# Kernel tuning notes

Measured on AMD Instinct MI355X. Metric: run time of the kernel, lower is better.

## Reference

```python
"""Hybrid streaming encoder: one inference step of DEPTH parallel-head-group layers for two request groups.

Each layer: pre-RMSNorm -> ONE combined input projection whose columns are split between
  mixer A: stick-breaking attention (8 heads x 64, QK-norm, no softmax, no positions, strictly causal), and
  mixer B: causal spatial gating unit (4 channel groups x 128, 128x128 lower-triangular position mixing per group
           inside 128-aligned position chunks),
each branch multiplied by its own SiLU gate path, outputs concatenated (512 + 512) -> ONE output projection -> residual add,
then the per-layer input embedding p[i] (256 -> D_MODEL) gated by sigmoid(RMSNorm(residual) W_g) is added to the residual.

Inputs:
  x_prompt (BATCH, SEQ, D_MODEL), x_sample (DEC_BATCH, DEC_SEQ, D_MODEL)
  cache_k, cache_v (DEPTH, DEC_BATCH, PAST_LEN, SB_HEADS, SB_HEAD_DIM): QK-normed keys / values of the cached frames
  p_prompt (DEPTH, BATCH, SEQ, 256), p_sample (DEPTH, DEC_BATCH, DEC_SEQ, 256)
  weights with a leading DEPTH axis.
Returns the tuple
  (y_prompt (BATCH, SEQ, D_MODEL),
   y_sample (DEC_BATCH, DEC_SEQ, D_MODEL),
   k_prompt (DEPTH, BATCH, SEQ, SB_HEADS, SB_HEAD_DIM),  v_prompt (same),
   k_sample (DEPTH, DEC_BATCH, DEC_SEQ, SB_HEADS, SB_HEAD_DIM), v_sample (same),
   sgu_v_sample (DEPTH, DEC_BATCH, DEC_SEQ, SGU_GROUPS, SGU_GROUP_W))
"""
import jax
import jax.numpy as jnp
from jax import lax

D_MODEL = 1024
BATCH = 2
SEQ = 8192
DEPTH = 1
DEC_BATCH = 8
DEC_SEQ = 16
PAST_LEN = 1024

PLE_DIM = 256
SB_HEADS = 8
SB_HEAD_DIM = 64
SB_WIDTH = SB_HEADS * SB_HEAD_DIM
SGU_GROUPS = 4
SGU_GROUP_W = 128
SGU_WIDTH = SGU_GROUPS * SGU_GROUP_W
SGU_CHUNK = 128
MIX_WIDTH = SB_WIDTH + SGU_WIDTH
IN_WIDTH = 4 * SB_WIDTH + 3 * SGU_WIDTH
SPLITS = (SB_WIDTH, 2 * SB_WIDTH, 3 * SB_WIDTH, 4 * SB_WIDTH,
          4 * SB_WIDTH + SGU_WIDTH, 4 * SB_WIDTH + 2 * SGU_WIDTH)
Q_BLOCK = 128
EPS = 1e-6


def rmsnorm(x, g):
    xf = x.astype(jnp.float32)
    y = xf * lax.rsqrt(jnp.mean(xf * xf, axis=-1, keepdims=True) + EPS)
    return (y * g.astype(jnp.float32)).astype(x.dtype)


def sb_attend(q, k, v, q_pos, k_pos):
    z = jnp.einsum('bqhd,bkhd->bhqk', q.astype(jnp.float32), k.astype(jnp.float32)) * (SB_HEAD_DIM ** -0.5)
    visible = (k_pos[None, :] < q_pos[:, None])[None, None]
    log_keep = jnp.where(visible, jax.nn.log_sigmoid(-z), 0.0)
    log_after = lax.cumsum(log_keep, axis=3, reverse=True) - log_keep
    weights = jnp.where(visible, jnp.exp(jax.nn.log_sigmoid(z) + log_after), 0.0)
    return jnp.einsum('bhqk,bkhd->bqhd', weights, v.astype(jnp.float32))


def sb_prompt(q, k, v):
    b, t = q.shape[0], q.shape[1]
    nb = t // Q_BLOCK
    qb = q.reshape(b, nb, Q_BLOCK, SB_HEADS, SB_HEAD_DIM).transpose(1, 0, 2, 3, 4)
    k_pos = jnp.arange(t)

    def block(args):
        q_blk, i = args
        return sb_attend(q_blk, k, v, i * Q_BLOCK + jnp.arange(Q_BLOCK), k_pos)

    out = lax.map(block, (qb, jnp.arange(nb)))
    return out.transpose(1, 0, 2, 3, 4).reshape(b, t, SB_HEADS, SB_HEAD_DIM)


def mixer_inputs(x, norm_g, w_in, q_norm_g, k_norm_g, sgu_norm_g):
    b, t = x.shape[0], x.shape[1]
    z = rmsnorm(x, norm_g) @ w_in
    q, k, v, g_sb, u, vs, g_sgu = jnp.split(z, SPLITS, axis=-1)
    q = rmsnorm(q.reshape(b, t, SB_HEADS, SB_HEAD_DIM), q_norm_g)
    k = rmsnorm(k.reshape(b, t, SB_HEADS, SB_HEAD_DIM), k_norm_g)
    v = v.reshape(b, t, SB_HEADS, SB_HEAD_DIM)
    u = jax.nn.gelu(u)
    vs = rmsnorm(jax.nn.gelu(vs).reshape(b, t, SGU_GROUPS, SGU_GROUP_W), sgu_norm_g)
    return q, k, v, g_sb, u, vs, g_sgu


def causal_spatial(sgu_w):
    mask = jnp.tril(jnp.ones((SGU_CHUNK, SGU_CHUNK), dtype=bool))
    return jnp.where(mask, sgu_w, 0.0).astype(jnp.float32)


def sgu_prompt(vs, sgu_w, sgu_b):
    b, t = vs.shape[0], vs.shape[1]
    n = t // SGU_CHUNK
    vc = vs.reshape(b, n, SGU_CHUNK, SGU_GROUPS, SGU_GROUP_W).astype(jnp.float32)
    s = jnp.einsum('gts,bnsgc->bntgc', causal_spatial(sgu_w), vc) \
        + sgu_b.T.astype(jnp.float32)[None, None, :, :, None]
    return s.reshape(b, t, SGU_WIDTH)


def sgu_sample(vs, sgu_w, sgu_b):
    b, t = vs.shape[0], vs.shape[1]
    w = causal_spatial(sgu_w)[:, :t, :t]
    s = jnp.einsum('gts,bsgc->btgc', w, vs.astype(jnp.float32)) \
        + sgu_b[:, :t].T.astype(jnp.float32)[None, :, :, None]
    return s.reshape(b, t, SGU_WIDTH)


def mixer_output(x, o_sb, g_sb, u, s, g_sgu, w_out, p, ple_norm_g, w_ple_gate, w_ple_proj):
    b, t = x.shape[0], x.shape[1]
    o = jnp.concatenate([
        o_sb.reshape(b, t, SB_WIDTH) * jax.nn.silu(g_sb.astype(jnp.float32)),
        u.astype(jnp.float32) * s * jax.nn.silu(g_sgu.astype(jnp.float32)),
    ], axis=-1).astype(x.dtype)
    h = x + o @ w_out
    gate = jax.nn.sigmoid(rmsnorm(h, ple_norm_g) @ w_ple_gate)
    return h + gate * (p @ w_ple_proj)


def setup_inputs(seed: int = 0) -> dict:
    key = jax.random.key(seed)
    ks = jax.random.split(key, 20)
    f32 = jnp.float32
    nrm = lambda k, shape: jax.random.normal(k, shape, f32)
    return {
        'x_prompt': nrm(ks[0], (BATCH, SEQ, D_MODEL)),
        'x_sample': nrm(ks[1], (DEC_BATCH, DEC_SEQ, D_MODEL)),
        'cache_k': nrm(ks[2], (DEPTH, DEC_BATCH, PAST_LEN, SB_HEADS, SB_HEAD_DIM)),
        'cache_v': nrm(ks[3], (DEPTH, DEC_BATCH, PAST_LEN, SB_HEADS, SB_HEAD_DIM)),
        'p_prompt': nrm(ks[4], (DEPTH, BATCH, SEQ, PLE_DIM)),
        'p_sample': nrm(ks[5], (DEPTH, DEC_BATCH, DEC_SEQ, PLE_DIM)),
        'norm_g': 1.0 + 0.02 * nrm(ks[6], (DEPTH, D_MODEL)),
        'w_in': nrm(ks[7], (DEPTH, D_MODEL, IN_WIDTH)) * D_MODEL ** -0.5,
        'q_norm_g': 1.0 + 0.02 * nrm(ks[8], (DEPTH, SB_HEAD_DIM)),
        'k_norm_g': 1.0 + 0.02 * nrm(ks[9], (DEPTH, SB_HEAD_DIM)),
        'sgu_norm_g': 1.0 + 0.02 * nrm(ks[10], (DEPTH, SGU_GROUPS, SGU_GROUP_W)),
        'sgu_w': nrm(ks[11], (DEPTH, SGU_GROUPS, SGU_CHUNK, SGU_CHUNK)) * SGU_CHUNK ** -0.5,
        'sgu_b': 1.0 + 0.02 * nrm(ks[12], (DEPTH, SGU_GROUPS, SGU_CHUNK)),
        'w_out': nrm(ks[13], (DEPTH, MIX_WIDTH, D_MODEL)) * MIX_WIDTH ** -0.5,
        'ple_norm_g': 1.0 + 0.02 * nrm(ks[14], (DEPTH, D_MODEL)),
        'w_ple_gate': nrm(ks[15], (DEPTH, D_MODEL, D_MODEL)) * D_MODEL ** -0.5,
        'w_ple_proj': nrm(ks[16], (DEPTH, PLE_DIM, D_MODEL)) * PLE_DIM ** -0.5,
    }


def reference(x_prompt, x_sample, cache_k, cache_v, p_prompt, p_sample, norm_g, w_in, q_norm_g,
              k_norm_g, sgu_norm_g, sgu_w, sgu_b, w_out, ple_norm_g, w_ple_gate, w_ple_proj):
    past = cache_k.shape[2]
    t_s = x_sample.shape[1]
    q_pos_s = past + jnp.arange(t_s)
    k_pos_s = jnp.arange(past + t_s)
    x_p, x_s = x_prompt, x_sample
    k_p_rows, v_p_rows, k_s_rows, v_s_rows, sgu_s_rows = [], [], [], [], []
    for l in range(DEPTH):
        q, k, v, g_sb, u, vs, g_sgu = mixer_inputs(x_p, norm_g[l], w_in[l], q_norm_g[l], k_norm_g[l], sgu_norm_g[l])
        o_sb = sb_prompt(q, k, v)
        s = sgu_prompt(vs, sgu_w[l], sgu_b[l])
        x_p = mixer_output(x_p, o_sb, g_sb, u, s, g_sgu, w_out[l], p_prompt[l],
                           ple_norm_g[l], w_ple_gate[l], w_ple_proj[l])
        k_p_rows.append(k)
        v_p_rows.append(v)
        q, k, v, g_sb, u, vs, g_sgu = mixer_inputs(x_s, norm_g[l], w_in[l], q_norm_g[l], k_norm_g[l], sgu_norm_g[l])
        k_all = jnp.concatenate([cache_k[l].astype(k.dtype), k], axis=1)
        v_all = jnp.concatenate([cache_v[l].astype(v.dtype), v], axis=1)
        o_sb = sb_attend(q, k_all, v_all, q_pos_s, k_pos_s)
        s = sgu_sample(vs, sgu_w[l], sgu_b[l])
        x_s = mixer_output(x_s, o_sb, g_sb, u, s, g_sgu, w_out[l], p_sample[l],
                           ple_norm_g[l], w_ple_gate[l], w_ple_proj[l])
        k_s_rows.append(k)
        v_s_rows.append(v)
        sgu_s_rows.append(vs)
    k_prompt = jnp.stack(k_p_rows)
    v_prompt = jnp.stack(v_p_rows)
    k_sample = jnp.stack(k_s_rows)
    v_sample = jnp.stack(v_s_rows)
    sgu_v_sample = jnp.stack(sgu_s_rows)
    return (x_p, x_s, k_prompt, v_prompt, k_sample, v_sample, sgu_v_sample)
```

## Files before the change

### kernel.hip

```cpp
#include <hip/hip_runtime.h>
#include <hip/hip_cooperative_groups.h>
#include <cstdio>
#include <cstdint>
namespace cg = cooperative_groups;

#ifndef PH_MASK
#define PH_MASK 31
#endif
#define PH_ON(k) (((PH_MASK) >> (k)) & 1)
#ifndef N_LAUNCH
#define N_LAUNCH 1
#endif

#define LAS __attribute__((address_space(3)))
#define UNROLL _Pragma("unroll")
typedef unsigned short bf16_t;
typedef short bf16x8 __attribute__((ext_vector_type(8)));
typedef float f32x4 __attribute__((ext_vector_type(4)));
typedef float f32x2 __attribute__((ext_vector_type(2)));
typedef float f32x16 __attribute__((ext_vector_type(16)));
typedef unsigned u32x4 __attribute__((ext_vector_type(4)));
typedef unsigned u32x2 __attribute__((ext_vector_type(2)));
typedef __bf16 bf2_t __attribute__((ext_vector_type(2)));

constexpr int MP = 16384, MS = 128, MT = MP + MS, MPAD = 65 * 256, INW = 3584;
constexpr float EPS = 1e-6f, QSCALE = 0.125f * 1.4426950408889634f;
constexpr size_t OFF_KP = (size_t)MT * 1024, OFF_VP = OFF_KP + (size_t)MP * 512, OFF_KS = OFF_VP + (size_t)MP * 512,
                 OFF_VS = OFF_KS + (size_t)MS * 512, OFF_SV = OFF_VS + (size_t)MS * 512;
constexpr size_t SZ_ACT = (size_t)MPAD * 1024 * 2, SZ_H = (size_t)MT * 512 * 2;
constexpr int SKEYS = 1040;
constexpr size_t SZ_KV = (size_t)MP * 512 * 2 + ((size_t)64 * SKEYS + 16) * 64 * 2;
constexpr size_t WS_XN = 0, WS_PB = WS_XN + SZ_ACT, WS_WIN = WS_PB + (size_t)MPAD * 256 * 2, WS_WOUT = WS_WIN + (size_t)INW * 1024 * 2,
                 WS_WG = WS_WOUT + 1024 * 1024 * 2, WS_WP = WS_WG + 1024 * 1024 * 2, WS_WSG = WS_WP + 1024 * 256 * 2,
                 WS_Q = WS_WSG + 4 * 128 * 128 * 2, WS_K = WS_Q + SZ_H, WS_V = WS_K + SZ_KV, WS_SG = WS_V + SZ_KV, WS_GU = WS_SG + SZ_H,
                 WS_VS = WS_GU + SZ_H, WS_SGG = WS_VS + SZ_H, WS_O = WS_SGG + SZ_H, WS_SSQ = WS_O + SZ_ACT,
                 WS_SSQS = WS_SSQ + (size_t)MPAD * 16 * 4, WS_BAR = WS_SSQS + 128 * 64 * 4, WS_XSC = WS_BAR + 16384, WS_END = WS_XSC + (size_t)MPAD * 4;
constexpr size_t WS_HB = WS_XN;
constexpr size_t WS_PP = WS_Q;
constexpr int STAGE_BYTES_C = 131072, XCH_BYTES = 8192, LDS_BYTES = STAGE_BYTES_C + XCH_BYTES + 16;

struct Params {
    const float *x_p, *x_s, *cache_k, *cache_v, *p_p, *p_s, *norm_g, *w_in, *q_g, *k_g, *sgu_g, *sgu_w, *sgu_b, *w_out, *ple_g, *w_gate, *w_proj;
    float* out; unsigned char* ws;
    int ph_lo, ph_hi;
};

__device__ __forceinline__ unsigned pk2(float a, float b) { f32x2 v = {a, b}; return __builtin_bit_cast(unsigned, __builtin_convertvector(v, bf2_t)); }
__device__ __forceinline__ float bflo(unsigned w) { return __uint_as_float(w << 16); }
__device__ __forceinline__ float bfhi(unsigned w) { return __uint_as_float(w & 0xffff0000u); }
__device__ __forceinline__ float sigmoid_f(float x) { return __builtin_amdgcn_rcpf(1.f + __expf(-x)); }
__device__ __forceinline__ float silu_f(float x) { return x * sigmoid_f(x); }
__device__ __forceinline__ float gelu_f(float x) { const float y = 1.5957691216f * (x + 0.044715f * x * x * x); return x * sigmoid_f(y); }
__device__ __forceinline__ float gelu_silu_f(float u, float g) {
    constexpr float L2E = 1.4426950408889634f, C1 = -1.5957691216f * L2E, C2 = C1 * 0.044715f;
    const float ea = __builtin_amdgcn_exp2f(u * (C1 + C2 * (u * u))), eb = __builtin_amdgcn_exp2f(g * (-L2E));
    return (u * g) * __builtin_amdgcn_rcpf((1.f + ea) * (1.f + eb));
}
__device__ __forceinline__ float dot4(f32x4 a) { return (a.x * a.x + a.y * a.y) + (a.z * a.z + a.w * a.w); }
__device__ __forceinline__ float wave_sum(float v) {
    UNROLL for (int o = 1; o < 64; o <<= 1) v += __shfl_xor(v, o);
    return v;
}
__device__ __forceinline__ u32x4 pack8(f32x4 a, f32x4 b) { u32x4 w; w.x = pk2(a.x, a.y); w.y = pk2(a.z, a.w); w.z = pk2(b.x, b.y); w.w = pk2(b.z, b.w); return w; }
__device__ __forceinline__ u32x2 pack4(f32x4 a) { u32x2 w; w.x = pk2(a.x, a.y); w.y = pk2(a.z, a.w); return w; }
template <bool KV>
__device__ __forceinline__ size_t tokhead_idx(int r, int head) {
    if (r < MP) return (size_t)((r >> 13) * 8 + head) * 8192 + (r & 8191);
    const int bh = ((r - MP) >> 4) * 8 + head, t = (r - MP) & 15;
    return (size_t)MP * 8 + (KV ? ((size_t)bh * SKEYS + 1024 + t) : ((size_t)bh * 16 + t));
}

#define XB_TMO      128
#define XB_XCNT(j)  (256  + 64 * (j))
#define XB_XSUB(j)  (1280 + 64 * (j))
#define XB_XGEN(j)  (2304 + 64 * (j))
#define XB_TOP      3328
#define XB_TOPGEN   3392
#define XCD_BAR_WORDS 3456
#define XB_SPIN_CAP (1u << 18)
__device__ __forceinline__ unsigned xb_ld(unsigned* p)              { return __hip_atomic_load(p, __ATOMIC_RELAXED, __HIP_MEMORY_SCOPE_AGENT); }
__device__ __forceinline__ unsigned xb_add(unsigned* p, unsigned v) { return __hip_atomic_fetch_add(p, v, __ATOMIC_RELAXED, __HIP_MEMORY_SCOPE_AGENT); }
__device__ __forceinline__ unsigned xb_xcc_id() { return (unsigned)__builtin_amdgcn_s_getreg((3 << 11) | 20) & 0xFu; }
#define XB_SPIN(cond, bar) do { unsigned _sp = 0; while (cond) { __builtin_amdgcn_s_sleep(1); \
    if ((++_sp & 255u) == 0u) { if (xb_ld(&(bar)[XB_TMO])) break; if (_sp > XB_SPIN_CAP) { atomicAdd(&(bar)[XB_TMO], 1u); break; } } } } while (0)
struct XcdBarrier { unsigned* bar; unsigned x; volatile LAS unsigned* st; };
__device__ __forceinline__ XcdBarrier xcd_barrier_post(unsigned* bar, volatile LAS unsigned* st) {
    XcdBarrier b; b.bar = bar; b.x = xb_xcc_id(); b.st = st;
    if (threadIdx.x == 0) (void)xb_add(&bar[XB_XCNT(b.x)], 1u);
    return b;
}
__device__ __forceinline__ void xcd_barrier_complete(unsigned* bar, unsigned x, unsigned& nloc, unsigned& nx) {
    const unsigned G = gridDim.x * gridDim.y * gridDim.z;
    unsigned sum, cnt, mine, sp = 0u;
    for (;;) {
        sum = 0u; cnt = 0u; mine = 0u;
        UNROLL for (unsigned j = 0; j < 16; ++j) { const unsigned c = xb_ld(&bar[XB_XCNT(j)]); sum += c; cnt += (c > 0u) ? 1u : 0u; mine = (j == x) ? c : mine; }
        if (sum == G) break;
        __builtin_amdgcn_s_sleep(1);
        if ((++sp & 255u) == 0u) { if (xb_ld(&bar[XB_TMO])) break; if (sp > XB_SPIN_CAP) { atomicAdd(&bar[XB_TMO], 1u); break; } }
    }
    nloc = mine > 0u ? mine : 1u; nx = cnt > 0u ? cnt : 1u;
}
__device__ __forceinline__ void xcd_barrier(const XcdBarrier& b) {
    asm volatile("s_waitcnt vmcnt(0)" ::: "memory");
    __syncthreads();
    if (threadIdx.x == 0) {
        unsigned* bar = b.bar;
        __builtin_amdgcn_s_waitcnt(0);
        unsigned nloc = b.st[0], nx = b.st[1];
        if (nloc == 0u) { xcd_barrier_complete(bar, b.x, nloc, nx); b.st[0] = nloc; b.st[1] = nx; }
        const unsigned old = xb_add(&bar[XB_XSUB(b.x)], 1u);
        const unsigned gen = old / nloc;
        if (old + 1u == (gen + 1u) * nloc) {
            __builtin_amdgcn_fence(__ATOMIC_RELEASE, "agent");
            asm volatile("s_waitcnt vmcnt(0)" ::: "memory");
            const unsigned og = xb_add(&bar[XB_TOP], 1u);
            const unsigned tg = og / nx;
            if (og + 1u == (tg + 1u) * nx) xb_add(&bar[XB_TOPGEN], 1u);
            else XB_SPIN(xb_ld(&bar[XB_TOPGEN]) == tg, bar);
            __builtin_amdgcn_fence(__ATOMIC_ACQUIRE, "agent");
            xb_add(&bar[XB_XGEN(b.x)], 1u);
            asm volatile("s_waitcnt vmcnt(0)" ::: "memory");
        } else {
            XB_SPIN(xb_ld(&bar[XB_XGEN(b.x)]) == gen, bar);
            __builtin_amdgcn_fence(__ATOMIC_ACQUIRE, "agent");
            asm volatile("s_waitcnt vmcnt(0)" ::: "memory");
        }
    }
    __syncthreads();
}

namespace pg8 {
constexpr int BM = 256, BK = 64, HALF = 128, HTB = HALF * BK * 2, STAGE_BYTES = 8 * HTB, NXCD = 8, WGM = 8;
__host__ __device__ __forceinline__ int lds_byte(int r, int c) { const int st = (r >> 4) * 2 + (c >> 5), rr = r & 15, cc = c & 31, ob = rr * 64 + cc * 2; return st * 1024 + (ob ^ (((ob >> 9) & 1) << 5)); }
__host__ __device__ __forceinline__ void stage_rc(int b, int& R, int& C) { const int st = b / 1024, sb = b % 1024, swz = sb ^ (((sb >> 9) & 1) << 5); R = (st >> 1) * 16 + swz / 64; C = (st & 1) * 32 + (swz % 64) / 2; }
__host__ __device__ __forceinline__ int perm32(int rho) { const int n = rho >> 4, i = rho & 15; return 8 * (i >> 2) + 4 * n + (i & 3); }
struct Unit { int pm, pn; };
struct Gemm { const bf16_t* A; const bf16_t* Bt; int M, N, K; };
struct StaticOrder {
    int nM, nN, nwg, G, c;
    __device__ void init(int M, int N, int G_, int c_) { nM = M / BM; nN = N / BM; nwg = nM * nN; G = G_; c = c_; }
    __device__ bool next(int i, Unit& u) const {
        const long L = (long)i * G + c; if (L >= nwg) return false;
        int wgid = (int)L; { const int q = nwg / NXCD, r = nwg % NXCD, xcd = wgid % NXCD, off = wgid / NXCD; wgid = (xcd < r ? xcd * (q + 1) : r * (q + 1) + (xcd - r) * q) + off; }
        const int nig = WGM * nN, gid = wgid / nig, fm = gid * WGM, gsz = (nM - fm) < WGM ? (nM - fm) : WGM;
        u.pm = fm + ((wgid % nig) % gsz); u.pn = (wgid % nig) / gsz; return true;
    }
};

template <class Epi, class Sched, bool SP2 = false>
__device__ __forceinline__ void gemm_phase(LAS unsigned char* lds, const Gemm g, const Sched& S, const Epi& E) {
    int tid = threadIdx.x; asm volatile("" : "+v"(tid));
    const int wid = __builtin_amdgcn_readfirstlane(tid >> 6), lane = tid & 63, wr = wid >> 2, wc = wid & 3, fr = lane & 15, fq = lane >> 4;
    const int K = g.K, nt = K / BK;
    unsigned voffA[2], voffB[2];
    UNROLL for (int i = 0; i < 2; ++i) { int R, C; stage_rc(tid * 16 + i * 8192, R, C); const int Rb = Epi::PERM ? ((R & ~31) + perm32(R & 31)) : R;
        voffA[i] = (unsigned)(R * K + C) * 2u; voffB[i] = (unsigned)(Rb * K + C) * 2u; }
    const size_t kstep = (size_t)(BK * 2);
    const size_t hstep = (size_t)HALF * K * 2;
    const size_t tstep = 2 * hstep;
    const unsigned ldsw = (unsigned)wid * 1024u;
    const int aoff = lds_byte(wr * 64 + fr, fq * 8), boff = lds_byte(wc * 32 + fr, fq * 8);
#define PG8_SA(b, h) (((b) * 2 + (h)) * HTB)
#define PG8_SB(b, h) ((4 + (b) * 2 + (h)) * HTB)
#define PG8_STAGE(bufoff, gbase, voff) do { _Pragma("unroll") for (int _i = 0; _i < 2; ++_i) \
        __builtin_amdgcn_global_load_lds((const unsigned*)((const char*)(gbase) + (voff)[_i]), (LAS unsigned*)(lds + (bufoff) + ldsw + _i * 8192), 16, 0, 0); } while (0)
#define PG8_LDA(dst, b, h) do { _Pragma("unroll") for (int m = 0; m < 4; ++m) _Pragma("unroll") for (int k = 0; k < 2; ++k) dst[m][k] = *(const LAS bf16x8*)(lds + PG8_SA(b, h) + aoff + m * 2048 + k * 1024); } while (0)
#define PG8_LDB(dst, b, h) do { _Pragma("unroll") for (int n = 0; n < 2; ++n) _Pragma("unroll") for (int k = 0; k < 2; ++k) dst[n][k] = *(const LAS bf16x8*)(lds + PG8_SB(b, h) + boff + n * 2048 + k * 1024); } while (0)
#define PG8_MMA(ai, bj, At, Bt) do { __builtin_amdgcn_s_setprio(1); _Pragma("unroll") for (int m = 0; m < 4; ++m) _Pragma("unroll") for (int n = 0; n < 2; ++n) _Pragma("unroll") for (int k = 0; k < 2; ++k) \
        acc[ai][bj][m][n] = __builtin_amdgcn_mfma_f32_16x16x32_bf16(Bt[n][k], At[m][k], acc[ai][bj][m][n], 0, 0, 0); __builtin_amdgcn_s_setprio(0); } while (0)
#define PG8_WAIT_V(n) asm volatile("s_waitcnt vmcnt(" #n ")" ::: "memory")
#define PG8_WAIT_L(n) asm volatile("s_waitcnt lgkmcnt(" #n ")" ::: "memory")
#define PG8_BAR __builtin_amdgcn_s_barrier()
#define PG8_SCHED __builtin_amdgcn_sched_barrier(0)
    Unit cur, nxt; int ui = 0;
    if (!S.next(0, cur)) return;
    f32x4 acc[2][2][4][2];
    UNROLL for (int a = 0; a < 2; ++a) UNROLL for (int b = 0; b < 2; ++b) UNROLL for (int m = 0; m < 4; ++m) UNROLL for (int n = 0; n < 2; ++n) acc[a][b][m][n] = (f32x4){0.f, 0.f, 0.f, 0.f};
    bf16x8 At[4][2], B0[2][2], B1[2][2];
    const char* cA = (const char*)g.A + (size_t)cur.pm * tstep; const char* cB = (const char*)g.Bt + (size_t)cur.pn * tstep;
    if constexpr (SP2) {
        PG8_STAGE(PG8_SB(0, 0), cB, voffB); PG8_STAGE(PG8_SB(0, 1), cB + hstep, voffB); PG8_STAGE(PG8_SA(0, 0), cA, voffA); PG8_STAGE(PG8_SA(0, 1), cA + hstep, voffA);
        if (wr == 1) PG8_BAR;
        PG8_WAIT_V(2); PG8_BAR;
        PG8_STAGE(PG8_SB(1, 0), cB + kstep, voffB); PG8_STAGE(PG8_SA(1, 0), cA + kstep, voffA); PG8_STAGE(PG8_SB(1, 1), cB + hstep + kstep, voffB);
        PG8_WAIT_V(6); PG8_BAR;
    } else {
    PG8_STAGE(PG8_SB(0, 0), cB, voffB); PG8_STAGE(PG8_SA(0, 0), cA, voffA); PG8_STAGE(PG8_SB(0, 1), cB + hstep, voffB); PG8_STAGE(PG8_SA(0, 1), cA + hstep, voffA);
    if (wr == 1) PG8_BAR;
    PG8_WAIT_V(4); PG8_BAR;
    PG8_STAGE(PG8_SB(1, 0), cB + kstep, voffB); PG8_STAGE(PG8_SA(1, 0), cA + kstep, voffA); PG8_STAGE(PG8_SB(1, 1), cB + hstep + kstep, voffB);
    PG8_WAIT_V(6); PG8_BAR;
    }
    for (;;) {
        const bool has_next = S.next(ui + 1, nxt);
        const char* nA = has_next ? (const char*)g.A + (size_t)nxt.pm * tstep : cA; const char* nB = has_next ? (const char*)g.Bt + (size_t)nxt.pn * tstep : cB;
        for (int t = 0; t < nt; t += 2) {
            const bool last = (t == nt - 2);
            const char* a1 = cA + (size_t)(t + 1) * kstep;
            const char* a2 = last ? nA : cA + (size_t)(t + 2) * kstep; const char* b2 = last ? nB : cB + (size_t)(t + 2) * kstep;
            const char* a3 = a2 + kstep; const char* b3 = b2 + kstep;
            if constexpr (SP2) {
// ... 38 lines not shown
#undef PG8_LDA
#undef PG8_LDB
#undef PG8_MMA
#undef PG8_WAIT_V
#undef PG8_WAIT_L
#undef PG8_BAR
#undef PG8_SCHED
}
}
using pg8::Unit;

#define XCH_BARRIER() do { asm volatile("s_waitcnt lgkmcnt(0)" ::: "memory"); __builtin_amdgcn_s_barrier(); asm volatile("" ::: "memory"); } while (0)

struct Epi1 {
    static constexpr bool PERM = true;
    unsigned char* ws; float* out; const float* qg; const float* kg; const float* sg; LAS float* xch;
    template <int TYPE>
    __device__ __forceinline__ void body(f32x4 (&acc)[2][2][4][2], const Unit& u, int wr, int wc, int fr, int fq) const {
        constexpr bool norm64 = TYPE < 2, norm128 = TYPE == 5, headlay = TYPE <= 2;
        const int half = u.pn & 1;
        const int rb = u.pm * 256 + wr * 64 + fr, lrow = wr * 64 + fr;
        if (norm64 || norm128) {
            UNROLL for (int ai = 0; ai < 2; ++ai) UNROLL for (int m = 0; m < 4; ++m) UNROLL for (int bj = 0; bj < 2; ++bj) {
                f32x4 t0 = acc[ai][bj][m][0], t1 = acc[ai][bj][m][1];
                if (TYPE == 5) { UNROLL for (int j = 0; j < 4; ++j) { t0[j] = gelu_f(t0[j]); t1[j] = gelu_f(t1[j]); } }
                float s = dot4(t0) + dot4(t1);
                asm volatile("" : "+v"(s));
                s += __shfl_xor(s, 16); s += __shfl_xor(s, 32);
                if (fq == 0) xch[((ai * 128 + m * 16 + lrow) * 4 + wc) * 2 + bj] = s;
            }
            XCH_BARRIER();
        }
        constexpr size_t bbase = TYPE == 0 ? WS_Q : TYPE == 1 ? WS_K : TYPE == 2 ? WS_V : TYPE == 3 ? WS_SG : TYPE == 4 ? WS_GU : TYPE == 5 ? WS_VS : WS_SGG;
        bf16_t* bdst = (bf16_t*)(ws + bbase);
        UNROLL for (int bj = 0; bj < 2; ++bj) {
            const int col = half * 256 + bj * 128 + wc * 32 + 8 * fq;
            f32x4 g0 = (f32x4){1.f, 1.f, 1.f, 1.f}, g1 = g0;
            if (norm64 || norm128) {
                const float* gp = (TYPE == 0 ? qg : (TYPE == 1 ? kg : sg)) + (norm128 ? col : (col & 63));
                g0 = *(const f32x4*)gp; g1 = *(const f32x4*)(gp + 4);
                if (TYPE == 0) { g0 = g0 * QSCALE; g1 = g1 * QSCALE; }
            }
            UNROLL for (int ai = 0; ai < 2; ++ai) UNROLL for (int m = 0; m < 4; ++m) {
                const int r = rb + ai * 128 + m * 16;
                if (r < MT) {
                    f32x4 v0 = acc[ai][bj][m][0], v1 = acc[ai][bj][m][1];
                    if (norm64) { const LAS float* xp = xch + ((ai * 128 + m * 16 + lrow) * 4 + (wc & 2)) * 2 + bj; const float rstd = rsqrtf((xp[0] + xp[2]) * (1.f / 64.f) + EPS); v0 = v0 * rstd * g0; v1 = v1 * rstd * g1; }
                    if (TYPE == 5) { asm volatile("" : "+v"(v0), "+v"(v1));
                        UNROLL for (int j = 0; j < 4; ++j) { v0[j] = gelu_f(v0[j]); v1[j] = gelu_f(v1[j]); } }
                    if (norm128) { const LAS float* xp = xch + ((ai * 128 + m * 16 + lrow) * 4) * 2 + bj; const float rstd = rsqrtf(((xp[0] + xp[2]) + (xp[4] + xp[6])) * (1.f / 128.f) + EPS); v0 = v0 * rstd * g0; v1 = v1 * rstd * g1; }
                    if (TYPE == 4) { UNROLL for (int j = 0; j < 4; ++j) { v0[j] = gelu_f(v0[j]); v1[j] = gelu_f(v1[j]); } }
                    if (TYPE == 3 || TYPE == 6) { UNROLL for (int j = 0; j < 4; ++j) { v0[j] = silu_f(v0[j]); v1[j] = silu_f(v1[j]); } }
                    if (TYPE == 2 && r < MP) {
                        const bf16x8 av = __builtin_bit_cast(bf16x8, pack8(v0, v1));
                        const int r16 = r - fr;
                        bf16_t* vtb = bdst + (size_t)((r16 >> 13) * 8 + (col >> 6)) * (8192 * 64) + (size_t)((r16 & 8191) >> 5) * 2048 + (size_t)(((wc & 1) * 2 + ((r16 >> 4) & 1)) * 512);
                        UNROLL for (int sel = 0; sel < 2; ++sel) {
                            bf16x8 bsel; UNROLL for (int e = 0; e < 8; ++e) bsel[e] = (8 * fq + e == 16 * sel + fr) ? (short)0x3F80 : (short)0;
                            const f32x4 dv = __builtin_amdgcn_mfma_f32_16x16x32_bf16(av, bsel, (f32x4){0.f, 0.f, 0.f, 0.f}, 0, 0, 0);
                            *(u32x2*)(vtb + (size_t)((16 * sel + fr + 32 * (fq & 1)) * 8 + (fq >> 1) * 4)) = pack4(dv);
                        }
                    } else {
                    const size_t bo = headlay ? (tokhead_idx<(TYPE == 1 || TYPE == 2)>(r, col >> 6) * 64 + (col & 63)) : ((size_t)r * 512 + col);
                    *(u32x4*)(bdst + bo) = pack8(v0, v1);
                    }
                    if (TYPE == 1 || TYPE == 2) {
                        float* fo = out + (r < MP ? (TYPE == 1 ? OFF_KP : OFF_VP) + (size_t)r * 512 : (TYPE == 1 ? OFF_KS : OFF_VS) + (size_t)(r - MP) * 512) + col;
                        __builtin_nontemporal_store(v0, (f32x4*)fo); __builtin_nontemporal_store(v1, (f32x4*)(fo + 4));
                    }
                    if (TYPE == 5) { if (r >= MP) { float* fo = out + OFF_SV + (size_t)(r - MP) * 512 + col; *(f32x4*)fo = v0; *(f32x4*)(fo + 4) = v1; } }
                }
                asm volatile("" ::: "memory");
            }
        }
    }
    __device__ __forceinline__ void body_ug(f32x4 (&acc)[2][2][4][2], const Unit& u, int wr, int wc, int fr, int fq) const {
        const int g = u.pn < 10 ? u.pn - 8 : u.pn - 10;
        const int rb = u.pm * 256 + wr * 64 + fr, col = g * 128 + wc * 32 + 8 * fq;
        bf16_t* bdst = (bf16_t*)(ws + WS_GU);
        UNROLL for (int ai = 0; ai < 2; ++ai) UNROLL for (int m = 0; m < 4; ++m) {
            const int r = rb + ai * 128 + m * 16;
            if (r < MT) {
                f32x4 v0, v1;
                UNROLL for (int j = 0; j < 4; ++j) { v0[j] = gelu_silu_f(acc[ai][0][m][0][j], acc[ai][1][m][0][j]); v1[j] = gelu_silu_f(acc[ai][0][m][1][j], acc[ai][1][m][1][j]); }
                *(u32x4*)(bdst + (size_t)r * 512 + col) = pack8(v0, v1);
            }
            asm volatile("" ::: "memory");
        }
    }
    __device__ __forceinline__ void operator()(f32x4 (&acc)[2][2][4][2], const Unit& u, int wr, int wc, int fr, int fq) const {
        asm volatile("" : "+v"(fr), "+v"(fq));
        switch (u.pn >> 1) {
            case 0: body<0>(acc, u, wr, wc, fr, fq); break;
            case 1: body<1>(acc, u, wr, wc, fr, fq); break;
            case 2: body<2>(acc, u, wr, wc, fr, fq); break;
            case 3: body<3>(acc, u, wr, wc, fr, fq); break;
            case 5: body<5>(acc, u, wr, wc, fr, fq); break;
            default: body_ug(acc, u, wr, wc, fr, fq); break;
        }
    }
};

struct Epi3 {
    static constexpr bool PERM = true;
    unsigned char* ws; float* out; const float* x_p; const float* x_s;
    struct X2 { u32x4 w[2][2]; float sc[2]; };
    __device__ __forceinline__ void load2(X2& X, int rb, int cb, int i0) const {
        const bf16_t* xn = (const bf16_t*)(ws + WS_XN); const float* xsc = (const float*)(ws + WS_XSC);
        UNROLL for (int k = 0; k < 2; ++k) { const int r = rb + ((i0 + k) >> 2) * 128 + ((i0 + k) & 3) * 16;
            X.sc[k] = xsc[r];
            UNROLL for (int bj = 0; bj < 2; ++bj) X.w[k][bj] = *(const u32x4*)(xn + (size_t)r * 1024 + cb + bj * 128); }
    }
    __device__ __forceinline__ void proc2(const X2& X, f32x4 (&acc)[2][2][4][2], const Unit& u, int rb, int cb, int wc, int fq, int i0) const {
        bf16_t* hb = (bf16_t*)(ws + WS_HB); float* ssq = (float*)(ws + WS_SSQ);
        UNROLL for (int k = 0; k < 2; ++k) {
            const int ai = (i0 + k) >> 2, m = (i0 + k) & 3, r = rb + ai * 128 + m * 16;
            const float sc = X.sc[k];
            float s = 0.f;
            UNROLL for (int bj = 0; bj < 2; ++bj) {
                const u32x4 w = X.w[k][bj];
                const f32x4 x0 = (f32x4){bflo(w.x), bfhi(w.x), bflo(w.y), bfhi(w.y)} * sc, x1 = (f32x4){bflo(w.z), bfhi(w.z), bflo(w.w), bfhi(w.w)} * sc;
                const f32x4 h0 = x0 + acc[ai][bj][m][0], h1 = x1 + acc[ai][bj][m][1];
                *(u32x4*)(hb + (size_t)r * 1024 + cb + bj * 128) = pack8(h0, h1);
                s += dot4(h0) + dot4(h1);
            }
            s += __shfl_xor(s, 16); s += __shfl_xor(s, 32);
            if (fq == 0) ssq[(size_t)r * 16 + u.pn * 4 + wc] = s;
        }
    }
    __device__ __forceinline__ void operator()(f32x4 (&acc)[2][2][4][2], const Unit& u, int wr, int wc, int fr, int fq) const {
        asm volatile("" : "+v"(fr), "+v"(fq));
        const int rb = u.pm * 256 + wr * 64 + fr, cb = u.pn * 256 + wc * 32 + 8 * fq;
        X2 xa, xb;
        load2(xa, rb, cb, 0); load2(xb, rb, cb, 2); asm volatile("" ::: "memory");
        proc2(xa, acc, u, rb, cb, wc, fq, 0); load2(xa, rb, cb, 4); asm volatile("" ::: "memory");
        proc2(xb, acc, u, rb, cb, wc, fq, 2); load2(xb, rb, cb, 6); asm volatile("" ::: "memory");
        proc2(xa, acc, u, rb, cb, wc, fq, 4);
        proc2(xb, acc, u, rb, cb, wc, fq, 6);
    }
};
struct EpiPP {
    static constexpr bool PERM = true;
    unsigned char* ws;
    __device__ __forceinline__ void operator()(f32x4 (&acc)[2][2][4][2], const Unit& u, int wr, int wc, int fr, int fq) const {
        const int rb = u.pm * 256 + wr * 64 + fr, cb = u.pn * 256 + wc * 32 + 8 * fq;
        bf16_t* pp = (bf16_t*)(ws + WS_PP);
        UNROLL for (int ai = 0; ai < 2; ++ai) UNROLL for (int m = 0; m < 4; ++m) {
            const int r = rb + ai * 128 + m * 16;
            if (r < MT) { UNROLL for (int bj = 0; bj < 2; ++bj) *(u32x4*)(pp + (size_t)r * 1024 + cb + bj * 128) = pack8(acc[ai][bj][m][0], acc[ai][bj][m][1]); }
        }
    }
};
struct Epi4 {
    static constexpr bool PERM = true;
    unsigned char* ws; float* out;
    struct Row { f32x4 pt; u32x4 hw[2], pw[2]; };
    __device__ __forceinline__ void load1(Row& R, int rb, int cb, int fq, int i) const {
        const bf16_t* pp = (const bf16_t*)(ws + WS_PP); const bf16_t* hb = (const bf16_t*)(ws + WS_HB); const float* ssq = (const float*)(ws + WS_SSQ);
        const int r = rb + (i >> 2) * 128 + (i & 3) * 16;
        R.pt = *(const f32x4*)(ssq + (size_t)r * 16 + 4 * fq);
        UNROLL for (int bj = 0; bj < 2; ++bj) { const size_t o = (size_t)r * 1024 + cb + bj * 128; R.hw[bj] = *(const u32x4*)(hb + o); R.pw[bj] = *(const u32x4*)(pp + o); }
    }
    __device__ __forceinline__ void proc1(const Row& R, f32x4 (&acc)[2][2][4][2], int rb, int cb, int i) const {
        const int ai = i >> 2, m = i & 3, r = rb + ai * 128 + m * 16;
        float t = (R.pt.x + R.pt.y) + (R.pt.z + R.pt.w);
        t += __shfl_xor(t, 16); t += __shfl_xor(t, 32);
        const float rstd = rsqrtf(t * (1.f / 1024.f) + EPS);
// ... 326 lines not shown
    UNROLL for (int tt = 0; tt < NB; ++tt) bias[tt] = P.sgu_b[g * 128 + 32 * tt + tl];
    u32x2 uu[4];
    { const size_t row = (size_t)(r0 + (SAMPLE ? (tl & 15) : tl));
      UNROLL for (int p = 0; p < 2; ++p) ld_group_pair(gub + row * 512 + ch0 + 16 * p, hh, true, uu[2 * p], uu[2 * p + 1]); }
    bf16x8 af[NB][2];
    UNROLL for (int kb = 0; kb < NB; ++kb) {
        f32x16 t = MFMA32(vr[kb][0], I0, zero16()); t = MFMA32(vr[kb][1], I1, t);
        af[kb][0] = packv(t, 0); af[kb][1] = packv(t, 1);
    }
    UNROLL for (int tt = 0; tt < NB; ++tt) {
        u32x2 un[4];
        if (tt + 1 < NB) { const size_t row = (size_t)(r0 + 32 * (tt + 1) + tl);
            UNROLL for (int p = 0; p < 2; ++p) ld_group_pair(gub + row * 512 + ch0 + 16 * p, hh, true, un[2 * p], un[2 * p + 1]); }
        f32x16 acc = zero16();
        UNROLL for (int kb = 0; kb <= tt; ++kb) UNROLL for (int c2 = 0; c2 < 2; ++c2) acc = MFMA32(af[kb][c2], wf[tt * (tt + 1) / 2 + kb][c2], acc);
        {
            const size_t row = (size_t)(r0 + (SAMPLE ? (tl & 15) : (32 * tt + tl)));
            UNROLL for (int p = 0; p < 2; ++p) {
                u32x2 oo[2];
                UNROLL for (int h2 = 0; h2 < 2; ++h2) { const int q = 2 * p + h2;
                    oo[h2].x = pk2(bflo(uu[q].x) * (acc[4 * q] + bias[tt]), bfhi(uu[q].x) * (acc[4 * q + 1] + bias[tt]));
                    oo[h2].y = pk2(bflo(uu[q].y) * (acc[4 * q + 2] + bias[tt]), bfhi(uu[q].y) * (acc[4 * q + 3] + bias[tt])); }
                st_group_pair(ob + row * 1024 + 512 + ch0 + 16 * p, hh, ok, oo[0], oo[1]);
            }
        }
        if (tt + 1 < NB) { UNROLL for (int q = 0; q < 4; ++q) uu[q] = un[q]; }
    }
}

__device__ __forceinline__ void phase2(const Params& P) {
    int tid = threadIdx.x; asm volatile("" : "+v"(tid));
    const int lane = tid & 63, wid = tid >> 6;
    const int gw = blockIdx.x * 8 + wid, NGW = gridDim.x * 8;
    const int tl = lane & 31, hh = lane >> 5;
    bf16x8 I0, I1;
    UNROLL for (int e = 0; e < 8; ++e) { I0[e] = (8 * hh + e == tl) ? (short)0x3F80 : (short)0; I1[e] = (16 + 8 * hh + e == tl) ? (short)0x3F80 : (short)0; }
    constexpr int N_AP = 16 * 256, N_AS = 64, N_SP = 128 * 16, N_SS = 8 * 16;
    const int gwp = wid * (int)gridDim.x + (int)blockIdx.x;
    const int G8 = (int)gridDim.x >> 3;
    const int gwx = ((gridDim.x & 7) == 0 ? ((int)(blockIdx.x & 7) * G8 + (int)(blockIdx.x >> 3)) : (int)blockIdx.x) * 8 + wid;
    for (int pass = 0; pass < 2; ++pass) {
        if ((pass == 0) != (wid >= 4)) {
            for (int it = gwx; it < N_AP; it += NGW) attn_dispatch(P, it + 64, lane, I0, I1);
        } else {
            for (int it = gwp; it < N_AS + N_SS + N_SP; it += NGW) {
                int r = it;
                if (r < N_AS) { attn_dispatch(P, r, lane, I0, I1); continue; } r -= N_AS;
                if (r < N_SS) { sgu_item<true>(P, r, lane, I0, I1); continue; } r -= N_SS;
                sgu_item<false>(P, r, lane, I0, I1);
            }
        }
    }
}

__global__ void __launch_bounds__(512, 2) mega(Params P) {
    extern __shared__ __attribute__((aligned(16))) unsigned char shm[];
    LAS unsigned char* lds = (LAS unsigned char*)shm;
    cg::grid_group grid = cg::this_grid();
#if N_LAUNCH == 1
    constexpr int lo = 0, hi = 5;
#else
    const int lo = P.ph_lo, hi = P.ph_hi;
#endif
    unsigned char* ws = P.ws;
    volatile LAS unsigned* bst = (volatile LAS unsigned*)(lds + STAGE_BYTES_C + XCH_BYTES);
    if (threadIdx.x < 4) bst[threadIdx.x] = 0u;
    __syncthreads();
    (void)xcd_barrier_post((unsigned*)(ws + WS_BAR), bst);
    if (P.ph_lo < 0) grid.sync();
#define SEAM(k) do { if (lo <= (k) && (k) + 1 < hi) { XcdBarrier xb_; xb_.bar = (unsigned*)(P.ws + WS_BAR); xb_.x = xb_xcc_id(); xb_.st = bst; xcd_barrier(xb_); } } while (0)
    if (PH_ON(0) && lo <= 0 && 0 < hi) phase0(P, lds);
    SEAM(0);
    if (PH_ON(1) && lo <= 1 && 1 < hi) {
        pg8::Gemm g{(const bf16_t*)(ws + WS_XN), (const bf16_t*)(ws + WS_WIN), MPAD, INW, 1024};
        pg8::StaticOrder S; S.init(MPAD, INW, (int)gridDim.x, (int)blockIdx.x);
        Epi1 E{ws, P.out, P.q_g, P.k_g, P.sgu_g, (LAS float*)(lds + STAGE_BYTES_C)};
        pg8::gemm_phase<Epi1, pg8::StaticOrder, true>(lds, g, S, E);
        const int G = (int)gridDim.x, rem = S.nwg % G;
        if (rem == 0) prep_late(P, lds, (int)blockIdx.x, G);
        else if ((int)blockIdx.x >= rem) prep_late(P, lds, (int)blockIdx.x - rem, G - rem);
    }
    SEAM(1);
    if (PH_ON(2) && lo <= 2 && 2 < hi) phase2(P);
    SEAM(2);
    if (PH_ON(3) && lo <= 3 && 3 < hi) {
        p3_sample(P, lds);
        {
            pg8::Gemm g{(const bf16_t*)(ws + WS_O), (const bf16_t*)(ws + WS_WOUT), MP, 1024, 1024};
            pg8::StaticOrder S; S.init(MP, 1024, (int)gridDim.x, (int)blockIdx.x);
            Epi3 E{ws, P.out, P.x_p, P.x_s};
            pg8::gemm_phase<Epi3, pg8::StaticOrder, true>(lds, g, S, E);
        }
    }
    SEAM(3);
    if (PH_ON(4) && lo <= 4 && 4 < hi) {
        p4_sample(P, lds);
        {
            pg8::Gemm g{(const bf16_t*)(ws + WS_PB), (const bf16_t*)(ws + WS_WP), MP, 1024, 256};
            pg8::StaticOrder S; S.init(MP, 1024, (int)gridDim.x, (int)blockIdx.x);
            EpiPP E{ws};
            pg8::gemm_phase<EpiPP, pg8::StaticOrder, true>(lds, g, S, E);
        }
        pg8::Gemm g{(const bf16_t*)(ws + WS_HB), (const bf16_t*)(ws + WS_WG), MP, 1024, 1024};
        pg8::StaticOrder S; S.init(MP, 1024, (int)gridDim.x, (int)blockIdx.x);
        Epi4 E{ws, P.out};
        pg8::gemm_phase<Epi4, pg8::StaticOrder, true>(lds, g, S, E);
    }
}

extern "C" void kernel_launch(void* const* d_in, const int* in_sizes, int n_in, void* d_out, int out_size, void* d_ws, size_t ws_size, hipStream_t stream) {
    static int grid = 0;
    if (grid == 0) {
        if (n_in != 17 || ws_size < WS_END) { fprintf(stderr, "kernel_launch: expected 17 inputs and >= %zu bytes of workspace (got %d, %zu)\n", (size_t)WS_END, n_in, ws_size); grid = -1; return; }
        int dev = 0, cus = 0, per_cu = 0;
        hipGetDevice(&dev);
        hipDeviceGetAttribute(&cus, hipDeviceAttributeMultiprocessorCount, dev);
        if (hipFuncSetAttribute((const void*)mega, hipFuncAttributeMaxDynamicSharedMemorySize, LDS_BYTES) != hipSuccess) { fprintf(stderr, "kernel_launch: hipFuncSetAttribute failed\n"); (void)hipGetLastError(); }
        if (hipOccupancyMaxActiveBlocksPerMultiprocessor(&per_cu, (const void*)mega, 512, LDS_BYTES) != hipSuccess || per_cu < 1) { fprintf(stderr, "kernel_launch: occupancy query gave %d\n", per_cu); (void)hipGetLastError(); per_cu = 1; }
        grid = cus * per_cu;
    }
    if (grid < 0) return;
    Params P{};
    P.x_p = (const float*)d_in[0]; P.x_s = (const float*)d_in[1]; P.cache_k = (const float*)d_in[2]; P.cache_v = (const float*)d_in[3];
    P.p_p = (const float*)d_in[4]; P.p_s = (const float*)d_in[5]; P.norm_g = (const float*)d_in[6]; P.w_in = (const float*)d_in[7];
    P.q_g = (const float*)d_in[8]; P.k_g = (const float*)d_in[9]; P.sgu_g = (const float*)d_in[10]; P.sgu_w = (const float*)d_in[11];
    P.sgu_b = (const float*)d_in[12]; P.w_out = (const float*)d_in[13]; P.ple_g = (const float*)d_in[14]; P.w_gate = (const float*)d_in[15];
    P.w_proj = (const float*)d_in[16];
    P.out = (float*)d_out; P.ws = (unsigned char*)d_ws;
    (void)hipMemsetAsync((unsigned char*)d_ws + WS_BAR, 0, 16384, stream);
#if N_LAUNCH == 1
    P.ph_lo = 0; P.ph_hi = 5;
    void* args[] = {&P};
    hipError_t e = hipLaunchCooperativeKernel((const void*)mega, dim3(grid), dim3(512), args, LDS_BYTES, stream);
    if (e != hipSuccess) fprintf(stderr, "kernel_launch: cooperative launch failed: %s (grid %d)\n", hipGetErrorString(e), grid);
#else
    for (int ph = 0; ph < 5; ++ph) {
        P.ph_lo = ph; P.ph_hi = ph + 1;
        hipLaunchKernelGGL(mega, dim3(grid), dim3(512), LDS_BYTES, stream, P);
    }
#endif
}
```

Baseline: 371.8 us.

## Overlap PLE projection GEMM with split-phase barrier after attention phase

Splits the grid barrier after phase 2 into arrive and wait halves. The independent PLE projection GEMM (p @ W_proj) now runs between them, so blocks do useful work instead of idling at the barrier. The GEMM's output gets its own workspace region, since the old aliased region (WS_Q) is still live at that point, and that region grows the workspace. The fused gelu*silu epilogue helper is also replaced by separate gelu and silu calls, which may cost a few extra transcendental operations.

New measurement: 366.7 us. No clear change (-1.4%).

```diff
diff --git a/kernel.hip b/kernel.hip
--- a/kernel.hip
+++ b/kernel.hip
@@ -34,9 +34,8 @@
                  WS_WG = WS_WOUT + 1024 * 1024 * 2, WS_WP = WS_WG + 1024 * 1024 * 2, WS_WSG = WS_WP + 1024 * 256 * 2,
                  WS_Q = WS_WSG + 4 * 128 * 128 * 2, WS_K = WS_Q + SZ_H, WS_V = WS_K + SZ_KV, WS_SG = WS_V + SZ_KV, WS_GU = WS_SG + SZ_H,
                  WS_VS = WS_GU + SZ_H, WS_SGG = WS_VS + SZ_H, WS_O = WS_SGG + SZ_H, WS_SSQ = WS_O + SZ_ACT,
-                 WS_SSQS = WS_SSQ + (size_t)MPAD * 16 * 4, WS_BAR = WS_SSQS + 128 * 64 * 4, WS_XSC = WS_BAR + 16384, WS_END = WS_XSC + (size_t)MPAD * 4;
+                 WS_SSQS = WS_SSQ + (size_t)MPAD * 16 * 4, WS_BAR = WS_SSQS + 128 * 64 * 4, WS_XSC = WS_BAR + 16384, WS_PP = WS_XSC + (size_t)MPAD * 4, WS_END = WS_PP + (size_t)MP * 1024 * 2;
 constexpr size_t WS_HB = WS_XN;
-constexpr size_t WS_PP = WS_Q;
 constexpr int STAGE_BYTES_C = 131072, XCH_BYTES = 8192, LDS_BYTES = STAGE_BYTES_C + XCH_BYTES + 16;
 
 struct Params {
@@ -51,11 +50,6 @@
 __device__ __forceinline__ float sigmoid_f(float x) { return __builtin_amdgcn_rcpf(1.f + __expf(-x)); }
 __device__ __forceinline__ float silu_f(float x) { return x * sigmoid_f(x); }
 __device__ __forceinline__ float gelu_f(float x) { const float y = 1.5957691216f * (x + 0.044715f * x * x * x); return x * sigmoid_f(y); }
-__device__ __forceinline__ float gelu_silu_f(float u, float g) {
-    constexpr float L2E = 1.4426950408889634f, C1 = -1.5957691216f * L2E, C2 = C1 * 0.044715f;
-    const float ea = __builtin_amdgcn_exp2f(u * (C1 + C2 * (u * u))), eb = __builtin_amdgcn_exp2f(g * (-L2E));
-    return (u * g) * __builtin_amdgcn_rcpf((1.f + ea) * (1.f + eb));
-}
 __device__ __forceinline__ float dot4(f32x4 a) { return (a.x * a.x + a.y * a.y) + (a.z * a.z + a.w * a.w); }
 __device__ __forceinline__ float wave_sum(float v) {
     UNROLL for (int o = 1; o < 64; o <<= 1) v += __shfl_xor(v, o);
@@ -118,6 +112,47 @@
             const unsigned tg = og / nx;
             if (og + 1u == (tg + 1u) * nx) xb_add(&bar[XB_TOPGEN], 1u);
             else XB_SPIN(xb_ld(&bar[XB_TOPGEN]) == tg, bar);
+            __builtin_amdgcn_fence(__ATOMIC_ACQUIRE, "agent");
+            xb_add(&bar[XB_XGEN(b.x)], 1u);
+            asm volatile("s_waitcnt vmcnt(0)" ::: "memory");
+        } else {
+            XB_SPIN(xb_ld(&bar[XB_XGEN(b.x)]) == gen, bar);
+            __builtin_amdgcn_fence(__ATOMIC_ACQUIRE, "agent");
+            asm volatile("s_waitcnt vmcnt(0)" ::: "memory");
+        }
+    }
+    __syncthreads();
+}
+
+__device__ __forceinline__ void xcd_barrier_arrive(const XcdBarrier& b) {
+    asm volatile("s_waitcnt vmcnt(0)" ::: "memory");
+    __syncthreads();
+    if (threadIdx.x == 0) {
+        unsigned* bar = b.bar;
+        __builtin_amdgcn_s_waitcnt(0);
+        unsigned nloc = b.st[0], nx = b.st[1];
+        if (nloc == 0u) { xcd_barrier_complete(bar, b.x, nloc, nx); b.st[0] = nloc; b.st[1] = nx; }
+        const unsigned old = xb_add(&bar[XB_XSUB(b.x)], 1u);
+        const unsigned gen = old / nloc;
+        unsigned flags = 0u, tg = 0u;
+        if (old + 1u == (gen + 1u) * nloc) {
+            __builtin_amdgcn_fence(__ATOMIC_RELEASE, "agent");
+            asm volatile("s_waitcnt vmcnt(0)" ::: "memory");
+            const unsigned og = xb_add(&bar[XB_TOP], 1u);
+            tg = og / nx;
+            flags = 1u;
+            if (og + 1u == (tg + 1u) * nx) { xb_add(&bar[XB_TOPGEN], 1u); flags = 3u; }
+        }
+        b.st[2] = gen; b.st[3] = flags | (tg << 2);
+    }
+}
+__device__ __forceinline__ void xcd_barrier_wait(const XcdBarrier& b) {
+    __syncthreads();
+    if (threadIdx.x == 0) {
+        unsigned* bar = b.bar;
+        const unsigned gen = b.st[2], fl = b.st[3], tg = fl >> 2;
+        if (fl & 1u) {
+            if (!(fl & 2u)) XB_SPIN(xb_ld(&bar[XB_TOPGEN]) == tg, bar);
             __builtin_amdgcn_fence(__ATOMIC_ACQUIRE, "agent");
             xb_add(&bar[XB_XGEN(b.x)], 1u);
             asm volatile("s_waitcnt vmcnt(0)" ::: "memory");
@@ -322,7 +357,7 @@
             const int r = rb + ai * 128 + m * 16;
             if (r < MT) {
                 f32x4 v0, v1;
-                UNROLL for (int j = 0; j < 4; ++j) { v0[j] = gelu_silu_f(acc[ai][0][m][0][j], acc[ai][1][m][0][j]); v1[j] = gelu_silu_f(acc[ai][0][m][1][j], acc[ai][1][m][1][j]); }
+                UNROLL for (int j = 0; j < 4; ++j) { v0[j] = gelu_f(acc[ai][0][m][0][j]) * silu_f(acc[ai][1][m][0][j]); v1[j] = gelu_f(acc[ai][0][m][1][j]) * silu_f(acc[ai][1][m][1][j]); }
                 *(u32x4*)(bdst + (size_t)r * 512 + col) = pack8(v0, v1);
             }
             asm volatile("" ::: "memory");
@@ -815,7 +850,15 @@
     }
     SEAM(1);
     if (PH_ON(2) && lo <= 2 && 2 < hi) phase2(P);
-    SEAM(2);
+    {
+        XcdBarrier xb_; xb_.bar = (unsigned*)(P.ws + WS_BAR); xb_.x = xb_xcc_id(); xb_.st = bst;
+        xcd_barrier_arrive(xb_);
+        pg8::Gemm g{(const bf16_t*)(ws + WS_PB), (const bf16_t*)(ws + WS_WP), MP, 1024, 256};
+        pg8::StaticOrder S; S.init(MP, 1024, (int)gridDim.x, (int)blockIdx.x);
+        EpiPP E{ws};
+        pg8::gemm_phase<EpiPP, pg8::StaticOrder, true>(lds, g, S, E);
+        xcd_barrier_wait(xb_);
+    }
     if (PH_ON(3) && lo <= 3 && 3 < hi) {
         p3_sample(P, lds);
         {
@@ -828,12 +871,6 @@
     SEAM(3);
     if (PH_ON(4) && lo <= 4 && 4 < hi) {
         p4_sample(P, lds);
-        {
-            pg8::Gemm g{(const bf16_t*)(ws + WS_PB), (const bf16_t*)(ws + WS_WP), MP, 1024, 256};
-            pg8::StaticOrder S; S.init(MP, 1024, (int)gridDim.x, (int)blockIdx.x);
-            EpiPP E{ws};
-            pg8::gemm_phase<EpiPP, pg8::StaticOrder, true>(lds, g, S, E);
-        }
         pg8::Gemm g{(const bf16_t*)(ws + WS_HB), (const bf16_t*)(ws + WS_WG), MP, 1024, 1024};
         pg8::StaticOrder S; S.init(MP, 1024, (int)gridDim.x, (int)blockIdx.x);
         Epi4 E{ws, P.out};
```
